# Performance work log

Hardware: AMD Instinct MI355X
Metric: run time of the kernel (lower is better)

The kernel has to match this reference:

```python
"""Two layers of a chunk-causal hybrid streaming encoder (parallel head groups:
Conformer convolution module || DSA indexer-selected sparse attention), followed
in each layer by a SwiGLU FFN, with DeepNorm post-normalisation.

Two request groups share all weights:
  (i)  x_prompt (BATCH, SEQ, D_MODEL): first SEQ frames of new streams, positions 0..SEQ-1.
  (ii) x_sample (DEC_BATCH, DEC_SEQ, D_MODEL): next DEC_SEQ frames of running streams,
       positions PAST_LEN..PAST_LEN+DEC_SEQ-1, with caches
       cache_k, cache_v   (DEPTH, DEC_BATCH, PAST_LEN, N_KV_HEADS, HEAD_DIM)  rotary-applied K, V
       cache_k_idx        (DEPTH, DEC_BATCH, PAST_LEN, IDX_DIM)               rotary-applied indexer keys
       state_conv         (DEPTH, DEC_BATCH, CONV_WIDTH-1, C_CONV)            last GLU-output rows

Returns the tuple
  (y_prompt      (BATCH, SEQ, D_MODEL),
   y_sample      (DEC_BATCH, DEC_SEQ, D_MODEL),
   new_k_p       (DEPTH, BATCH, SEQ, N_KV_HEADS, HEAD_DIM),
   new_v_p       (DEPTH, BATCH, SEQ, N_KV_HEADS, HEAD_DIM),
   new_kidx_p    (DEPTH, BATCH, SEQ, IDX_DIM),
   new_conv_p    (DEPTH, BATCH, CONV_WIDTH-1, C_CONV),
   new_k_s       (DEPTH, DEC_BATCH, DEC_SEQ, N_KV_HEADS, HEAD_DIM),
   new_v_s       (DEPTH, DEC_BATCH, DEC_SEQ, N_KV_HEADS, HEAD_DIM),
   new_kidx_s    (DEPTH, DEC_BATCH, DEC_SEQ, IDX_DIM),
   new_conv_s    (DEPTH, DEC_BATCH, CONV_WIDTH-1, C_CONV))
"""
import jax, jax.numpy as jnp
from jax import lax

D_MODEL = 1024
BATCH = 4
SEQ = 4096
DEPTH = 2
DEC_BATCH = 16
DEC_SEQ = 64
PAST_LEN = 4096

CHUNK = 64
C_CONV = D_MODEL // 2
CONV_WIDTH = 31
HEAD_DIM = 64
N_HEADS = (D_MODEL // 2) // HEAD_DIM
N_KV_HEADS = 2
GROUP = N_HEADS // N_KV_HEADS
ATTN_WIDTH = N_HEADS * HEAD_DIM
MIX_WIDTH = C_CONV + ATTN_WIDTH
N_IDX_HEADS = 8
IDX_DIM = 64
TOPK_MAX = 256
ROPE_THETA = 10000.0
QUERY_BLOCK = 128
D_FF = -(-8 * D_MODEL // (3 * 256)) * 256
IN_DIM = 2 * C_CONV + (N_HEADS + 2 * N_KV_HEADS) * HEAD_DIM + N_IDX_HEADS * IDX_DIM + IDX_DIM + N_IDX_HEADS
ALPHA = (2 * DEPTH) ** 0.25
BETA = (8 * DEPTH) ** -0.25
ATTN_SCALE = HEAD_DIM ** -0.5
IDX_SCALE = IDX_DIM ** -0.5
IDX_HEAD_SCALE = N_IDX_HEADS ** -0.5
LN_EPS = 1e-5


def layer_norm(x, g, b):
    xf = x.astype(jnp.float32)
    mu = jnp.mean(xf, axis=-1, keepdims=True)
    var = jnp.mean(jnp.square(xf - mu), axis=-1, keepdims=True)
    y = (xf - mu) * lax.rsqrt(var + LN_EPS) * g.astype(jnp.float32) + b.astype(jnp.float32)
    return y.astype(x.dtype)


def rope(x, pos):
    half = x.shape[-1] // 2
    inv = ROPE_THETA ** (-jnp.arange(half, dtype=jnp.float32) / half)
    ang = pos.astype(jnp.float32)[:, None] * inv[None, :]
    cos = jnp.cos(ang)[None, :, None, :]
    sin = jnp.sin(ang)[None, :, None, :]
    xf = x.astype(jnp.float32)
    x1, x2 = xf[..., :half], xf[..., half:]
    return jnp.concatenate([x1 * cos - x2 * sin, x2 * cos + x1 * sin], axis=-1).astype(x.dtype)


def conv_mixer(u, conv_state, conv_w, conv_b, ln_g, ln_b):
    full = jnp.concatenate([conv_state.astype(u.dtype), u], axis=1)
    y = lax.conv_general_dilated(full, conv_w[:, None, :].astype(u.dtype), window_strides=(1,),
                                 padding='VALID', dimension_numbers=('NWC', 'WIO', 'NWC'),
                                 feature_group_count=C_CONV) + conv_b
    y = jax.nn.silu(layer_norm(y, ln_g, ln_b))
    return y, full[:, -(CONV_WIDTH - 1):]


def dsa_attention(q, k, v, qi, ki, wi, q_pos, topk):
    B, T = q.shape[0], q.shape[1]
    S = k.shape[1]
    qb = min(QUERY_BLOCK, T)
    nb = T // qb
    key_chunk = jnp.arange(S, dtype=jnp.int32) // CHUNK
    ki32 = ki.astype(jnp.float32)
    bidx = jnp.arange(B)[:, None, None]

    def block(args):
        q_b, qi_b, wi_b, pos_b = args
        q_chunk = pos_b // CHUNK
        admit = key_chunk[None, :] <= q_chunk[:, None]
        dots = jnp.einsum('bqhd,bsd->bqhs', qi_b.astype(jnp.float32), ki32) * IDX_SCALE
        score = jnp.einsum('bqh,bqhs->bqs', wi_b.astype(jnp.float32), jax.nn.relu(dots))
        score = jnp.where(admit[None], score, -jnp.inf)
        _, idx = lax.top_k(score, topk)
        valid = (idx // CHUNK) <= q_chunk[None, :, None]
        kg = k[bidx, idx].astype(jnp.float32)
        vg = v[bidx, idx].astype(jnp.float32)
        qg = q_b.reshape(B, qb, N_KV_HEADS, GROUP, HEAD_DIM).astype(jnp.float32)
        logits = jnp.einsum('bqgrd,bqkgd->bqgrk', qg, kg) * ATTN_SCALE
        logits = jnp.where(valid[:, :, None, None, :], logits, -jnp.inf)
        p = jax.nn.softmax(logits, axis=-1)
        o = jnp.einsum('bqgrk,bqkgd->bqgrd', p, vg)
        return o.reshape(B, qb, ATTN_WIDTH).astype(q.dtype)

    def split(a):
        return jnp.moveaxis(a.reshape((B, nb, qb) + a.shape[2:]), 1, 0)

    out = lax.map(block, (split(q), split(qi), split(wi), q_pos.reshape(nb, qb)))
    return jnp.moveaxis(out, 0, 1).reshape(B, T, ATTN_WIDTH)


def trunk_layer(x, conv_state, k_past, v_past, ki_past,
                w_in, conv_w, conv_b, cln_g, cln_b, w_o, ln1_g, ln1_b,
                w_gate_up, w_down, ln2_g, ln2_b):
    B, T, _ = x.shape
    past = k_past.shape[1]
    pos = jnp.arange(T, dtype=jnp.int32) + past
    sizes = (C_CONV, C_CONV, ATTN_WIDTH, N_KV_HEADS * HEAD_DIM, N_KV_HEADS * HEAD_DIM,
             N_IDX_HEADS * IDX_DIM, IDX_DIM, N_IDX_HEADS)
    points = [sum(sizes[:i + 1]) for i in range(len(sizes) - 1)]
    h = x @ w_in
    a, g, q, k, v, qi, ki, wi = jnp.split(h, points, axis=-1)
    u = a * jax.nn.sigmoid(g)
    conv_out, new_conv = conv_mixer(u, conv_state, conv_w, conv_b, cln_g, cln_b)
    q = rope(q.reshape(B, T, N_HEADS, HEAD_DIM), pos)
    k = rope(k.reshape(B, T, N_KV_HEADS, HEAD_DIM), pos)
    v = v.reshape(B, T, N_KV_HEADS, HEAD_DIM)
    qi = rope(qi.reshape(B, T, N_IDX_HEADS, IDX_DIM), pos)
    ki = rope(ki[:, :, None, :], pos)[:, :, 0]
    wi = wi * IDX_HEAD_SCALE
    k_all = jnp.concatenate([k_past.astype(k.dtype), k], axis=1)
    v_all = jnp.concatenate([v_past.astype(v.dtype), v], axis=1)
    ki_all = jnp.concatenate([ki_past.astype(ki.dtype), ki], axis=1)
    topk = min(TOPK_MAX, k_all.shape[1] // 4)
    attn_out = dsa_attention(q, k_all, v_all, qi, ki_all, wi, pos, topk)
    mix = jnp.concatenate([conv_out, attn_out], axis=-1) @ w_o
    x = layer_norm(ALPHA * x + mix, ln1_g, ln1_b)
    gate, up = jnp.split(x @ w_gate_up, 2, axis=-1)
    ffn = (jax.nn.silu(gate) * up) @ w_down
    x = layer_norm(ALPHA * x + ffn, ln2_g, ln2_b)
    return x, k, v, ki, new_conv


def setup_inputs(seed: int = 0) -> dict:
    key = jax.random.key(seed)
    ks = jax.random.split(key, 20)

    def nrm(k, shape, s):
        return jax.random.normal(k, shape, jnp.float32) * s

    return {
        "x_prompt": nrm(ks[0], (BATCH, SEQ, D_MODEL), 1.0),
        "x_sample": nrm(ks[1], (DEC_BATCH, DEC_SEQ, D_MODEL), 1.0),
        "cache_k": nrm(ks[2], (DEPTH, DEC_BATCH, PAST_LEN, N_KV_HEADS, HEAD_DIM), 1.0),
        "cache_v": nrm(ks[3], (DEPTH, DEC_BATCH, PAST_LEN, N_KV_HEADS, HEAD_DIM), 1.0),
        "cache_k_idx": nrm(ks[4], (DEPTH, DEC_BATCH, PAST_LEN, IDX_DIM), 1.0),
        "state_conv": nrm(ks[5], (DEPTH, DEC_BATCH, CONV_WIDTH - 1, C_CONV), 0.5),
        "w_in": nrm(ks[6], (DEPTH, D_MODEL, IN_DIM), D_MODEL ** -0.5),
        "conv_w": nrm(ks[7], (DEPTH, CONV_WIDTH, C_CONV), CONV_WIDTH ** -0.5),
        "conv_b": nrm(ks[8], (DEPTH, C_CONV), 0.02),
        "conv_ln_g": 1.0 + nrm(ks[9], (DEPTH, C_CONV), 0.02),
        "conv_ln_b": nrm(ks[10], (DEPTH, C_CONV), 0.02),
        "w_o": nrm(ks[11], (DEPTH, MIX_WIDTH, D_MODEL), MIX_WIDTH ** -0.5 * BETA),
        "ln1_g": 1.0 + nrm(ks[12], (DEPTH, D_MODEL), 0.02),
        "ln1_b": nrm(ks[13], (DEPTH, D_MODEL), 0.02),
        "w_gate_up": nrm(ks[14], (DEPTH, D_MODEL, 2 * D_FF), D_MODEL ** -0.5),
        "w_down": nrm(ks[15], (DEPTH, D_FF, D_MODEL), D_FF ** -0.5 * BETA),
        "ln2_g": 1.0 + nrm(ks[16], (DEPTH, D_MODEL), 0.02),
        "ln2_b": nrm(ks[17], (DEPTH, D_MODEL), 0.02),
    }


def reference(x_prompt, x_sample, cache_k, cache_v, cache_k_idx, state_conv,
              w_in, conv_w, conv_b, conv_ln_g, conv_ln_b, w_o, ln1_g, ln1_b,
              w_gate_up, w_down, ln2_g, ln2_b):
    Bp = x_prompt.shape[0]
    dt = x_prompt.dtype
    empty_kv = jnp.zeros((Bp, 0, N_KV_HEADS, HEAD_DIM), dt)
    empty_ki = jnp.zeros((Bp, 0, IDX_DIM), dt)
    zero_conv = jnp.zeros((Bp, CONV_WIDTH - 1, C_CONV), dt)
    hp, hs = x_prompt, x_sample
    kp, vp, kip, cp = [], [], [], []
    ksl, vsl, kisl, csl = [], [], [], []
    for l in range(DEPTH):
        w = (w_in[l], conv_w[l], conv_b[l], conv_ln_g[l], conv_ln_b[l], w_o[l],
             ln1_g[l], ln1_b[l], w_gate_up[l], w_down[l], ln2_g[l], ln2_b[l])
        hp, k1, v1, ki1, c1 = trunk_layer(hp, zero_conv, empty_kv, empty_kv, empty_ki, *w)
        hs, k2, v2, ki2, c2 = trunk_layer(hs, state_conv[l], cache_k[l], cache_v[l], cache_k_idx[l], *w)
        kp.append(k1); vp.append(v1); kip.append(ki1); cp.append(c1)
        ksl.append(k2); vsl.append(v2); kisl.append(ki2); csl.append(c2)
    return (hp, hs,
            jnp.stack(kp), jnp.stack(vp), jnp.stack(kip), jnp.stack(cp),
            jnp.stack(ksl), jnp.stack(vsl), jnp.stack(kisl), jnp.stack(csl))
```

## Files before the change

kernel.hip:

```cpp
#include <hip/hip_runtime.h>
#include <hip/hip_cooperative_groups.h>
#include <cstdio>
#include <cstdint>
namespace cg = cooperative_groups;

#ifndef DUP_PART
#define DUP_PART 0
#endif
#ifndef MK_COOP
#define MK_COOP 1
#endif

typedef unsigned short bf16_t;
typedef short bf16x8 __attribute__((ext_vector_type(8)));
typedef float f32x4 __attribute__((ext_vector_type(4)));
typedef float f32x16 __attribute__((ext_vector_type(16)));
typedef unsigned u32x4 __attribute__((ext_vector_type(4)));

constexpr int DM = 1024, TP = 16384, TSM = 1024, TT = TP + TSM;
constexpr int NIN = 2376, NINP = 2560, DFF = 2816, NGU = 5632;
constexpr int NTHR = 512, NQ = 8;
constexpr int SP = 4096, SS = 4160;
constexpr int LDS_BYTES = NQ * SS * 4 + NQ * 256 * 2;
constexpr float ALPHA = 1.4142135623730951f;
constexpr float LN_EPS = 1e-5f;

constexpr size_t O_YP = 0, O_YS = 16777216, O_KP = 17825792, O_VP = 22020096, O_KIP = 26214400, O_CP = 28311552,
                 O_KS = 28434432, O_VS = 28696576, O_KIS = 28958720, O_CS = 29089792;

struct Params {
    const float *x_prompt, *x_sample, *cache_k, *cache_v, *cache_ki, *state_conv;
    const float *w_in, *conv_w, *conv_b, *cln_g, *cln_b, *w_o, *ln1_g, *ln1_b, *w_gu, *w_dn, *ln2_g, *ln2_b;
    float* out;
    bf16_t *win_t, *wo_t, *wgu_t, *wdn_t;
    float2* trig;
    bf16_t *kp, *vp, *kip, *ks, *vs, *kis;
    bf16_t* ab;
    float* F;
    bf16_t *act, *u, *q, *qi;
    float* wi;
    unsigned* bar;
};

typedef const __attribute__((address_space(4))) Params KP;
__device__ __forceinline__ KP& kparams() { KP* k = (KP*)__builtin_amdgcn_kernarg_segment_ptr(); asm volatile("" : "+s"(k)); return *k; }
__device__ __forceinline__ unsigned pk_bf16(float lo, float hi) { unsigned r; asm volatile("v_cvt_pk_bf16_f32 %0, %1, %2" : "=v"(r) : "v"(lo), "v"(hi)); return r; }
__device__ __forceinline__ float bf_lo(unsigned v) { return __uint_as_float(v << 16); }
__device__ __forceinline__ float bf_hi(unsigned v) { return __uint_as_float(v & 0xffff0000u); }
__device__ __forceinline__ int opaque_tid() { int t = threadIdx.x; asm volatile("" : "+v"(t)); return t; }
__device__ __forceinline__ unsigned tokey(float f) { unsigned u = __float_as_uint(f); return (u & 0x80000000u) ? ~u : (u | 0x80000000u); }
__device__ __forceinline__ float sigmoidf_(float x) { return 1.0f / (1.0f + __expf(-x)); }

__device__ __forceinline__ int perm_in(int n) {
    const int tile = n >> 8, bj = (n >> 7) & 1, wc = (n >> 5) & 3, i = n & 31;
    if (tile < 4) { const int ch = 128 * tile + 32 * wc + i; return bj ? 512 + ch : ch; }
    if (tile < 6) return 1024 + ((tile - 4) * 4 + wc) * 64 + i + 32 * bj;
    if (tile == 6) return (wc < 2) ? 1536 + wc * 64 + i + 32 * bj : 1664 + 64 * bj + 32 * (wc - 2) + i;
    if (tile < 9) return 1792 + ((tile - 7) * 4 + wc) * 64 + i + 32 * bj;
    if (wc == 0) return 2304 + i + 32 * bj;
    if (wc == 1 && bj == 0 && i < 8) return 2368 + i;
    return -1;
}
__device__ __forceinline__ int perm_gu(int n) { const int tile = n >> 8, bj = (n >> 7) & 1, w = n & 127; const int ch = 128 * tile + w; return bj ? DFF + ch : ch; }

template <int MODE>
__device__ __forceinline__ void transpose_tiles(const float* __restrict__ W, bf16_t* __restrict__ Wt, int K, int N, int Np, float* lds0, int& cursor) {
    const int tk = K >> 6, tn = Np >> 6, nt = tk * tn, tid5 = opaque_tid(), vb = tid5 >> 8, tid = tid5 & 255;
    float* lds = lds0 + vb * (64 * 65);
    const int VG = 2 * (int)gridDim.x;
    int f0 = 2 * (int)blockIdx.x - cursor; if (f0 < 0) f0 += VG;
    int f1 = 2 * (int)blockIdx.x + 1 - cursor; if (f1 < 0) f1 += VG;
    cursor = (cursor + nt) % VG;
    const int fmin = f0 < f1 ? f0 : f1, first = vb ? f1 : f0;
    for (int it = 0; fmin + it * VG < nt; ++it) {
// ... 41 lines not shown
        transpose_tiles<1>(p.w_in + (size_t)l * DM * NIN, p.win_t + (size_t)l * NINP * DM, DM, NIN, NINP, (float*)lds, cursor);
        transpose_tiles<0>(p.w_o + (size_t)l * DM * DM, p.wo_t + (size_t)l * DM * DM, DM, DM, DM, (float*)lds, cursor);
        transpose_tiles<2>(p.w_gu + (size_t)l * DM * NGU, p.wgu_t + (size_t)l * NGU * DM, DM, NGU, NGU, (float*)lds, cursor);
        transpose_tiles<0>(p.w_dn + (size_t)l * DFF * DM, p.wdn_t + (size_t)l * DM * DFF, DFF, DM, DM, (float*)lds, cursor);
    }
    __syncthreads();
    convert_chunks(p.x_prompt, p.ab, 1, TP * 128, TP * 128);
    convert_chunks(p.x_sample, p.ab + (size_t)TP * DM, 1, TSM * 128, TSM * 128);
    convert_cache(p, 0);
    for (int i = blockIdx.x * NTHR + opaque_tid(); i < SS * 32; i += gridDim.x * NTHR) {
        const int pos = i >> 5, f = i & 31;
        const float inv = exp2f(-(float)f * (13.287712379549449f / 32.0f));
        const float angf = (float)pos * inv;
        const double rev = (double)angf * 0.15915494309189535;
        const double fr = rev - __builtin_rint(rev);
        const float ang = (float)(fr * 6.283185307179586);
        p.trig[i] = make_float2(__cosf(ang), __sinf(ang));
    }
}

namespace pg8 {
#define PG8_LAS __attribute__((address_space(3)))
typedef unsigned short bf16_t;
typedef short bf16x8 __attribute__((ext_vector_type(8)));
typedef float f32x4 __attribute__((ext_vector_type(4)));
typedef unsigned u32x4 __attribute__((ext_vector_type(4)));
constexpr int BM = 256, BK = 64, HALF = 128, HTB = HALF * BK * 2  , STAGE_BYTES = 8 * HTB, NXCD = 8, WGM = 8;

__host__ __device__ __forceinline__ int lds_byte(int r, int c) { const int st = (r >> 4) * 2 + (c >> 5), rr = r & 15, cc = c & 31, ob = rr * 64 + cc * 2; return st * 1024 + (ob ^ (((ob >> 9) & 1) << 5)); }
__host__ __device__ __forceinline__ void stage_rc(int b, int& R, int& C) { const int st = b / 1024, sb = b % 1024, swz = sb ^ (((sb >> 9) & 1) << 5); R = (st >> 1) * 16 + swz / 64; C = (st & 1) * 32 + (swz % 64) / 2; }
__host__ __device__ __forceinline__ int perm32(int rho) { const int n = rho >> 4, i = rho & 15; return 8 * (i >> 2) + 4 * n + (i & 3); }

struct Unit { int pm, pn; };
struct Gemm { const bf16_t* A; const bf16_t* Bt; int M, N, K; };

struct StaticOrder {
    int nM, nN, nwg, G, c;
    __host__ __device__ void init(int M, int N, int G_, int c_) { nM = M / BM; nN = N / BM; nwg = nM * nN; G = G_; c = c_; }
    __host__ __device__ bool next(int i, Unit& u) const {
        const long L = (long)i * G + c; if (L >= nwg) return false;
        int wgid = (int)L; { const int q = nwg / NXCD, r = nwg % NXCD, xcd = wgid % NXCD, off = wgid / NXCD; wgid = (xcd < r ? xcd * (q + 1) : r * (q + 1) + (xcd - r) * q) + off; }
        const int nig = WGM * nN, gid = wgid / nig, fm = gid * WGM, gsz = (nM - fm) < WGM ? (nM - fm) : WGM;
        u.pm = fm + ((wgid % nig) % gsz); u.pn = (wgid % nig) / gsz; return true;
    }
    __device__ __forceinline__ void a_ready(const Unit&) const {}
    __device__ __forceinline__ void done(const Unit&) const {}
};

__device__ __forceinline__ unsigned cvt_pk_bf16(float lo, float hi) { unsigned r; asm volatile("v_cvt_pk_bf16_f32 %0, %1, %2" : "=v"(r) : "v"(lo), "v"(hi)); return r; }
template <class Epi, class Sched, bool ALIGN_EPI = false, bool SP2 = false>
__device__ __forceinline__ void gemm_phase(PG8_LAS unsigned char* lds, const Gemm g, const Sched& S, const Epi& E) {
    const int tid = opaque_tid(), wid = __builtin_amdgcn_readfirstlane(tid >> 6), lane = tid & 63, wr = wid >> 2, wc = wid & 3, fr = lane & 15, fq = lane >> 4;
    const int K = g.K, nt = K / BK;
    unsigned voffA[2], voffB[2];
#pragma unroll
    for (int i = 0; i < 2; ++i) { int R, C; stage_rc(tid * 16 + i * 8192, R, C); const int Rb = Epi::PERM ? ((R & ~31) + perm32(R & 31)) : R;
        voffA[i] = (unsigned)(R * K + C) * 2u; voffB[i] = (unsigned)(Rb * K + C) * 2u; }
    const size_t kstep = (size_t)(BK * 2);
    const size_t hstep = (size_t)HALF * K * 2;
    const size_t tstep = 2 * hstep;
    const unsigned ldsw = (unsigned)wid * 1024u;
    const int aoff = lds_byte(wr * 64 + fr, fq * 8), boff = lds_byte(wc * 32 + fr, fq * 8);
#define PG8_SA(b, h) (((b) * 2 + (h)) * HTB)
#define PG8_SB(b, h) ((4 + (b) * 2 + (h)) * HTB)
#define PG8_STAGE(bufoff, gbase, voff) do { _Pragma("unroll") for (int _i = 0; _i < 2; ++_i) \
        __builtin_amdgcn_global_load_lds((const unsigned*)((const char*)(gbase) + (voff)[_i]), (PG8_LAS unsigned*)(lds + (bufoff) + ldsw + _i * 8192), 16, 0, 0); } while (0)
#define PG8_LDA(dst, b, h) do { _Pragma("unroll") for (int m = 0; m < 4; ++m) _Pragma("unroll") for (int k = 0; k < 2; ++k) dst[m][k] = *(const PG8_LAS bf16x8*)(lds + PG8_SA(b, h) + aoff + m * 2048 + k * 1024); } while (0)
#define PG8_LDB(dst, b, h) do { _Pragma("unroll") for (int n = 0; n < 2; ++n) _Pragma("unroll") for (int k = 0; k < 2; ++k) dst[n][k] = *(const PG8_LAS bf16x8*)(lds + PG8_SB(b, h) + boff + n * 2048 + k * 1024); } while (0)
#define PG8_MMA(ai, bj, At, Bt) do { __builtin_amdgcn_s_setprio(1); _Pragma("unroll") for (int m = 0; m < 4; ++m) _Pragma("unroll") for (int n = 0; n < 2; ++n) _Pragma("unroll") for (int k = 0; k < 2; ++k) \
        acc[ai][bj][m][n] = __builtin_amdgcn_mfma_f32_16x16x32_bf16(Bt[n][k], At[m][k], acc[ai][bj][m][n], 0, 0, 0); __builtin_amdgcn_s_setprio(0); } while (0)
#define PG8_WAIT_V(n) asm volatile("s_waitcnt vmcnt(" #n ")" ::: "memory")
#define PG8_WAIT_L(n) asm volatile("s_waitcnt lgkmcnt(" #n ")" ::: "memory")
#define PG8_BAR __builtin_amdgcn_s_barrier()
#define PG8_SCHED __builtin_amdgcn_sched_barrier(0)
    Unit cur, nxt; int ui = 0;
    if (!S.next(0, cur)) return;
    f32x4 acc[2][2][4][2];
#pragma unroll
    for (int a = 0; a < 2; ++a)
#pragma unroll
        for (int b = 0; b < 2; ++b)
#pragma unroll
            for (int m = 0; m < 4; ++m)
#pragma unroll
                for (int n = 0; n < 2; ++n) acc[a][b][m][n] = (f32x4){0.f, 0.f, 0.f, 0.f};
    bf16x8 At[4][2], B0[2][2], B1[2][2];
// ... 237 lines not shown
            for (int n = 0; n < 2; ++n) {
                float a[4];
#pragma unroll
                for (int j = 0; j < 4; ++j) { const float g = acc[ai][0][m][n][j]; a[j] = g * sigmoidf_(g) * acc[ai][1][m][n][j]; }
                uint2 w; w.x = pk_bf16(a[0], a[1]); w.y = pk_bf16(a[2], a[3]);
                *(uint2*)(p.act + (size_t)row * DFF + 128 * u.pn + 32 * wc + n * 16 + fq * 4) = w;
            }
        }
    }
};
struct EpiDn {
    static constexpr bool PERM = false, AFTER_DRAIN = false;
    int pad_;
    __device__ __forceinline__ void operator()(const AccT& acc, const pg8::Unit& u, int wr, int wc, int fr, int fq) const {
        KP& p = kparams();
#pragma unroll
        for (int ai = 0; ai < 2; ++ai)
#pragma unroll
        for (int m = 0; m < 4; ++m) {
            float* fo = p.F + (size_t)(u.pm * 256 + ai * 128 + wr * 64 + m * 16 + fr) * DM;
#pragma unroll
            for (int bj = 0; bj < 2; ++bj)
#pragma unroll
            for (int n = 0; n < 2; ++n) {
                const int c = u.pn * 256 + bj * 128 + wc * 32 + n * 16 + fq * 4;
                const float4 x = *(const float4*)(fo + c);
                const pg8::f32x4 a = acc[ai][bj][m][n];
                *(float4*)(fo + c) = make_float4(ALPHA * x.x + a[0], ALPHA * x.y + a[1], ALPHA * x.z + a[2], ALPHA * x.w + a[3]);
            }
        }
    }
};
template <class Epi>
__device__ __forceinline__ void gemm_run(const bf16_t* A, const bf16_t* Bt, int N, int K, unsigned char* lds, const Epi& e) {
    pg8::Gemm g; g.A = A; g.Bt = Bt; g.M = TT; g.N = N; g.K = K;
    pg8::StaticOrder S; S.init(TT, N, (int)gridDim.x, (int)blockIdx.x);
    pg8::gemm_phase<Epi, pg8::StaticOrder, true, true>((PG8_LAS unsigned char*)lds, g, S, e);
}

__device__ __forceinline__ void ln_phase(KP& p, int l, int which) {
    const int tid = opaque_tid(), lane = tid & 63, wid = tid >> 6;
    const float* g = (which == 1 ? p.ln1_g : p.ln2_g) + l * DM;
    const float* bb = (which == 1 ? p.ln1_b : p.ln2_b) + l * DM;
    const bool fin = (which == 2 && l == 1);
    for (int row = blockIdx.x * 8 + wid; row < TT; row += gridDim.x * 8) {
        float* fr = p.F + (size_t)row * DM;
        float4 v[4];
        float s = 0.f;
#pragma unroll
        for (int i = 0; i < 4; ++i) { v[i] = *(const float4*)(fr + i * 256 + lane * 4); s += (v[i].x + v[i].y) + (v[i].z + v[i].w); }
#pragma unroll
        for (int o = 32; o >= 1; o >>= 1) s += __shfl_xor(s, o);
        const float mean = s * (1.0f / 1024.0f);
        float q = 0.f;
#pragma unroll
        for (int i = 0; i < 4; ++i) { const float a = v[i].x - mean, b = v[i].y - mean, c = v[i].z - mean, d = v[i].w - mean; q += (a * a + b * b) + (c * c + d * d); }
#pragma unroll
        for (int o = 32; o >= 1; o >>= 1) q += __shfl_xor(q, o);
        const float rstd = rsqrtf(q * (1.0f / 1024.0f) + LN_EPS);
#pragma unroll
        for (int i = 0; i < 4; ++i) {
            const int c = i * 256 + lane * 4;
            const float4 gg = *(const float4*)(g + c), be = *(const float4*)(bb + c);
            const float4 o = make_float4((v[i].x - mean) * rstd * gg.x + be.x, (v[i].y - mean) * rstd * gg.y + be.y, (v[i].z - mean) * rstd * gg.z + be.z, (v[i].w - mean) * rstd * gg.w + be.w);
            if (fin) *(float4*)(p.out + (size_t)row * DM + c) = o;
            else {
                *(float4*)(fr + c) = o;
                uint2 w; w.x = pk_bf16(o.x, o.y); w.y = pk_bf16(o.z, o.w);
                *(uint2*)(p.ab + (size_t)row * DM + c) = w;
            }
        }
    }
}

__device__ __forceinline__ void conv_unit(KP& p, int l, int cu, unsigned char* lds) {
    const int tid5 = opaque_tid(), hb = tid5 >> 8, tid = tid5 & 255, lane = tid & 63, wid = tid >> 6;
    const int row0 = cu * 16;
    bool isS; int b, t0, pos; tok_decode(row0, isS, b, t0, pos);
    const int seq_row0 = row0 - t0, tb = t0 + 8 * hb;
    unsigned* xs = (unsigned*)(lds + hb * 40960);
    float* red = (float*)(lds + 81920 + hb * 512);
    const unsigned* ug = (const unsigned*)p.u;
    __syncthreads();
    {
        const int nneg = tb < 30 ? 30 - tb : 0;
#pragma unroll
        for (int i = 0; i < 38; ++i) {
            const int tok = tb - 30 + i;
            const int tokc = tok < 0 ? 0 : tok;
            unsigned v = ug[(size_t)(seq_row0 + tokc) * 256 + tid];
            if (i < 30 && i < nneg) {
                v = 0u;
                if (isS) { const float2 s = *(const float2*)(p.state_conv + ((size_t)(l * 16 + b) * 30 + (30 + tok)) * 512 + 2 * tid); v = pk_bf16(s.x, s.y); }
            }
            xs[i * 256 + tid] = v;
        }
    }
    float cw0[31], cw1[31];
#pragma unroll
    for (int w = 0; w < 31; ++w) { const float2 c = *(const float2*)(p.conv_w + ((size_t)l * 31 + w) * 512 + 2 * tid); cw0[w] = c.x; cw1[w] = c.y; }
    const float2 cb = *(const float2*)(p.conv_b + l * 512 + 2 * tid);
#pragma unroll 2
    for (int t = 0; t < 8; ++t) {
        float a0 = cb.x, a1 = cb.y;
        const unsigned* xr = xs + t * 256 + tid;
#pragma unroll
        for (int w = 0; w < 31; ++w) { const unsigned v = xr[w * 256]; a0 += bf_lo(v) * cw0[w]; a1 += bf_hi(v) * cw1[w]; }
        float s = a0 + a1, q = a0 * a0 + a1 * a1;
#pragma unroll
        for (int o = 32; o >= 1; o >>= 1) { s += __shfl_xor(s, o); q += __shfl_xor(q, o); }
        if (lane == 0) { red[(wid * 8 + t) * 2] = s; red[(wid * 8 + t) * 2 + 1] = q; }
        xs[t * 256 + tid] = pk_bf16(a0, a1);
    }
    __syncthreads();
    const float2 lg = *(const float2*)(p.cln_g + l * 512 + 2 * tid);
    const float2 lb = *(const float2*)(p.cln_b + l * 512 + 2 * tid);
#pragma unroll 4
    for (int t = 0; t < 8; ++t) {
        const float s = (red[t * 2] + red[(8 + t) * 2]) + (red[(16 + t) * 2] + red[(24 + t) * 2]);
        const float q = (red[t * 2 + 1] + red[(8 + t) * 2 + 1]) + (red[(16 + t) * 2 + 1] + red[(24 + t) * 2 + 1]);
        const float mean = s * (1.0f / 512.0f);
        const float var = fmaxf(q * (1.0f / 512.0f) - mean * mean, 0.f);
        const float rstd = rsqrtf(var + LN_EPS);
        const unsigned v = xs[t * 256 + tid];
        float a = (bf_lo(v) - mean) * rstd * lg.x + lb.x, c = (bf_hi(v) - mean) * rstd * lg.y + lb.y;
        a = a * sigmoidf_(a); c = c * sigmoidf_(c);
        *(unsigned*)(p.ab + (size_t)(row0 + 8 * hb + t) * DM + 2 * tid) = pk_bf16(a, c);
    }
    __syncthreads();
}

__device__ __forceinline__ void attn_unit(KP& p, int isS, int b, int t0, unsigned char* lds) {
    const int tid = opaque_tid(), lane = tid & 63, wid = tid >> 6, r = lane & 31, hh = lane >> 5;
    unsigned* sc = (unsigned*)lds;
    unsigned short* idxl = (unsigned short*)(lds + NQ * SS * 4) + wid * 256;
    const int row0 = isS ? TP + b * 64 + t0 : b * 4096 + t0;
    const int S = isS ? SS : ((t0 >> 6) + 1) * 64;
    const bf16_t* KI = isS ? p.kis + (size_t)b * SS * 64 : p.kip + (size_t)b * SP * 64;
    const bf16_t* Kc = isS ? p.ks + (size_t)b * SS * 128 : p.kp + (size_t)b * SP * 128;
    const bf16_t* Vc = isS ? p.vs + (size_t)b * SS * 128 : p.vp + (size_t)b * SP * 128;
    __syncthreads();
    {
        bf16x8 qf[2][4];
#pragma unroll
        for (int gq = 0; gq < 2; ++gq)
#pragma unroll
            for (int ks = 0; ks < 4; ++ks) qf[gq][ks] = *(const bf16x8*)(p.qi + (size_t)(row0 + 4 * gq + (r >> 3)) * 512 + (r & 7) * 64 + ks * 16 + hh * 8);
        float w[8][4];
#pragma unroll
        for (int q = 0; q < 8; ++q) { const float4 t = *(const float4*)(p.wi + (size_t)(row0 + q) * 8 + 4 * hh); w[q][0] = t.x; w[q][1] = t.y; w[q][2] = t.z; w[q][3] = t.w; }
        const int ntile = S >> 5;
        auto ldk = [&](int kt, bf16x8 (&kf)[4]) {
            const bf16_t* kr = KI + (size_t)(kt * 32 + r) * 64 + hh * 8;
#pragma unroll
            for (int ks = 0; ks < 4; ++ks) kf[ks] = *(const bf16x8*)(kr + ks * 16);
        };
        auto comp = [&](int kt, const bf16x8 (&kf)[4]) {
#pragma unroll
            for (int gq = 0; gq < 2; ++gq) {
                f32x16 d;
#pragma unroll
                for (int i = 0; i < 16; ++i) d[i] = 0.f;
#pragma unroll
                for (int ks = 0; ks < 4; ++ks) d = __builtin_amdgcn_mfma_f32_32x32x16_bf16(qf[gq][ks], kf[ks], d, 0, 0, 0);
                float s[4];
#pragma unroll
                for (int q = 0; q < 4; ++q) {
                    const float* wq = w[4 * gq + q];
                    s[q] = (wq[0] * fmaxf(d[4 * q], 0.f) + wq[1] * fmaxf(d[4 * q + 1], 0.f)) + (wq[2] * fmaxf(d[4 * q + 2], 0.f) + wq[3] * fmaxf(d[4 * q + 3], 0.f));
                    s[q] += __shfl_xor(s[q], 32);
                    s[q] += 0.0f;
                }
                const float a0 = hh ? s[2] : s[0], a1 = hh ? s[3] : s[1];
                sc[(4 * gq + hh * 2) * SS + kt * 32 + r] = tokey(a0);
                sc[(4 * gq + hh * 2 + 1) * SS + kt * 32 + r] = tokey(a1);
            }
        };
        bf16x8 ka[4], kb[4];
        int kt = wid;
        if (kt < ntile) ldk(kt, ka);
        for (; kt < ntile; kt += 16) {
            if (kt + 8 < ntile) ldk(kt + 8, kb);
            comp(kt, ka);
            if (kt + 16 < ntile) ldk(kt + 16, ka);
            if (kt + 8 < ntile) comp(kt + 8, kb);
        }
    }
    __syncthreads();
    const int Ksel = S < 256 ? S : 256;
    for (int rep = 0; rep < (DUP_PART == 2 ? 2 : 1); ++rep)
    if (S <= 256) {
        for (int i = lane; i < S; i += 64) idxl[i] = (unsigned short)i;
    } else {
        unsigned key[65];
        const unsigned* myr = sc + wid * SS;
        const int nslot = S >> 6;
#pragma unroll
        for (int s = 0; s < 65; ++s) key[s] = (s < nslot) ? myr[s * 64 + lane] : 0u;
        unsigned P = 0; bool exact = false;
        for (int bit = 31; bit >= 0; --bit) {
            const unsigned C = P | (1u << bit);
            int cnt = 0;
#pragma unroll
            for (int sg = 0; sg < 13; ++sg) {
                if (sg * 5 < nslot) {
#pragma unroll
                    for (int s = sg * 5; s < sg * 5 + 5; ++s) cnt += __builtin_popcountll(__ballot(key[s] >= C));
                }
            }
            if (cnt >= 256) { P = C; if (cnt == 256) { exact = true; break; } }
        }
        const unsigned Tg = exact ? P - 1u : P;
        const unsigned long long lt = (1ull << lane) - 1ull;
        int base = 0;
#pragma unroll
        for (int sg = 0; sg < 13; ++sg) {
            if (sg * 5 < nslot) {
#pragma unroll
                for (int s = sg * 5; s < sg * 5 + 5; ++s) {
                    const bool g = key[s] > Tg;
                    const unsigned long long m = __ballot(g);
                    if (g) idxl[base + __builtin_popcountll(m & lt)] = (unsigned short)(s * 64 + lane);
                    base += __builtin_popcountll(m);
                }
            }
        }
        const int need = 256 - base;
        if (need > 0) {
            int tb = 0;
#pragma unroll
            for (int s = 0; s < 65; ++s) {
                const bool e = (key[s] == Tg) && (s < nslot);
                const unsigned long long m = __ballot(e);
                const int rk = tb + __builtin_popcountll(m & lt);
                if (e && rk < need) idxl[base + rk] = (unsigned short)(s * 64 + lane);
                tb += __builtin_popcountll(m);
            }
        }
    }
    __syncthreads();
    const int row = row0 + wid;
    float* Pl = (float*)(sc + wid * SS);
    for (int rep = 0; rep < (DUP_PART == 3 ? 2 : 1); ++rep) {
    {
        bf16x8 qa[8];
#pragma unroll
        for (int ks = 0; ks < 8; ++ks) {
            const int kk = ks * 16 + hh * 8, g = kk >> 6, d = kk & 63;
            const bool valid = (r < 8) && ((r >> 2) == g);
            bf16x8 z;
#pragma unroll
            for (int j = 0; j < 8; ++j) z[j] = 0;
            qa[ks] = valid ? *(const bf16x8*)(p.q + (size_t)row * 512 + r * 64 + d) : z;
        }
        auto ldq = [&](int tile, bf16x8 (&kf)[8]) {
            const int key = tile * 32 + r;
            const int id = (key < Ksel) ? (int)idxl[key] : 0;
            const bf16_t* kr = Kc + (size_t)id * 128 + hh * 8;
#pragma unroll
            for (int ks = 0; ks < 8; ++ks) kf[ks] = *(const bf16x8*)(kr + ks * 16);
        };
        auto cmq = [&](int tile, const bf16x8 (&kf)[8]) {
            const int key = tile * 32 + r;
            f32x16 d;
#pragma unroll
            for (int i = 0; i < 16; ++i) d[i] = 0.f;
#pragma unroll
            for (int ks = 0; ks < 8; ++ks) d = __builtin_amdgcn_mfma_f32_32x32x16_bf16(qa[ks], kf[ks], d, 0, 0, 0);
            const bool ok = key < Ksel;
            *(float4*)(Pl + key * 8 + 4 * hh) = make_float4(ok ? d[0] : -INFINITY, ok ? d[1] : -INFINITY, ok ? d[2] : -INFINITY, ok ? d[3] : -INFINITY);
        };
        bf16x8 ka[8], kb[8];
        ldq(0, ka);
#pragma unroll 1
        for (int tile = 0; tile < 8; tile += 2) {
            ldq(tile + 1, kb);
            cmq(tile, ka);
            if (tile + 2 < 8) ldq(tile + 2, ka);
            cmq(tile + 1, kb);
        }
    }
    {
        float lg[8][4];
#pragma unroll
        for (int tile = 0; tile < 8; ++tile) { const float4 t = *(const float4*)(Pl + (tile * 32 + r) * 8 + 4 * hh); lg[tile][0] = t.x; lg[tile][1] = t.y; lg[tile][2] = t.z; lg[tile][3] = t.w; }
#pragma unroll
        for (int i = 0; i < 4; ++i) {
            float mx = lg[0][i];
#pragma unroll
            for (int tile = 1; tile < 8; ++tile) mx = fmaxf(mx, lg[tile][i]);
#pragma unroll
            for (int o = 16; o >= 1; o >>= 1) mx = fmaxf(mx, __shfl_xor(mx, o));
            float sm = 0.f;
#pragma unroll
            for (int tile = 0; tile < 8; ++tile) { lg[tile][i] = exp2f(lg[tile][i] - mx); sm += lg[tile][i]; }
#pragma unroll
            for (int o = 16; o >= 1; o >>= 1) sm += __shfl_xor(sm, o);
            const float inv = 1.0f / sm;
#pragma unroll
            for (int tile = 0; tile < 8; ++tile) lg[tile][i] *= inv;
        }
#pragma unroll
        for (int tile = 0; tile < 8; ++tile) *(float4*)(Pl + (tile * 32 + r) * 8 + 4 * hh) = make_float4(lg[tile][0], lg[tile][1], lg[tile][2], lg[tile][3]);
    }
    }
    __syncthreads();
    {
        const int sub = lane & 15, kq = lane >> 4, g = sub >> 3;
        typedef float f32x2 __attribute__((ext_vector_type(2)));
        f32x2 acc[4][4];
        for (int rep = 0; rep < (DUP_PART == 4 ? 2 : 1); ++rep) {
#pragma unroll
        for (int h = 0; h < 4; ++h)
#pragma unroll
            for (int i = 0; i < 4; ++i) acc[h][i] = (f32x2){0.f, 0.f};
        auto ldv = [&](int k0, u32x4 (&v)[8]) {
#pragma unroll
            for (int j = 0; j < 8; ++j) { const int id = idxl[k0 + 4 * j + kq]; v[j] = *(const u32x4*)(Vc + (size_t)id * 128 + sub * 8); }
        };
        auto cmv = [&](int k0, const u32x4 (&v)[8]) {
#pragma unroll
            for (int j = 0; j < 8; ++j) {
                const float4 pp = *(const float4*)(Pl + (k0 + 4 * j + kq) * 8 + 4 * g);
                const float ph[4] = {pp.x, pp.y, pp.z, pp.w};
#pragma unroll
                for (int i = 0; i < 4; ++i) {
                    const f32x2 vv = (f32x2){bf_lo(v[j][i]), bf_hi(v[j][i])};
#pragma unroll
                    for (int h = 0; h < 4; ++h) acc[h][i] += vv * ph[h];
                }
            }
        };
        u32x4 va[8], vb[8];
        ldv(0, va);
#pragma unroll 1
        for (int k0 = 0; k0 < Ksel; k0 += 64) {
            if (k0 + 32 < Ksel) ldv(k0 + 32, vb);
            cmv(k0, va);
            if (k0 + 64 < Ksel) ldv(k0 + 64, va);
            if (k0 + 32 < Ksel) cmv(k0 + 32, vb);
        }
        }
#pragma unroll
        for (int h = 0; h < 4; ++h)
#pragma unroll
            for (int i = 0; i < 4; ++i) {
                float x = acc[h][i].x, y = acc[h][i].y;
                x += __shfl_xor(x, 16); y += __shfl_xor(y, 16);
                x += __shfl_xor(x, 32); y += __shfl_xor(y, 32);
                acc[h][i] = (f32x2){x, y};
            }
        if (kq == 0) {
#pragma unroll
            for (int h = 0; h < 4; ++h) {
                u32x4 w;
                w.x = pk_bf16(acc[h][0].x, acc[h][0].y); w.y = pk_bf16(acc[h][1].x, acc[h][1].y);
                w.z = pk_bf16(acc[h][2].x, acc[h][2].y); w.w = pk_bf16(acc[h][3].x, acc[h][3].y);
                *(u32x4*)(p.ab + (size_t)row * DM + 512 + (4 * g + h) * 64 + (sub & 7) * 8) = w;
            }
        }
    }
}

__device__ __forceinline__ void mixer_unit(KP& p, int l, int pair, int u, unsigned char* lds) {
    if (u < 544) {
        int isS, b, t0;
        if (u < 32) { isS = 1; b = 4 * pair + (u >> 3); t0 = (u & 7) * 8; }
        else { const int j = u - 32; isS = 0; b = pair; t0 = (63 - (j >> 3)) * 64 + (j & 7) * 8; }
        attn_unit(p, isS, b, t0, lds);
    } else { const int j = u - 544; conv_unit(p, l, (j < 256) ? pair * 256 + j : 1024 + pair * 16 + (j - 256), lds); }
}
__device__ __forceinline__ void mixer_phase(KP& p, int l, unsigned char* lds) {
    const int G = gridDim.x;
    const bool fast = (G == 256);
    const int x = blockIdx.x & 7, jb = blockIdx.x >> 3, rb = (x & 1) * 32 + jb;
    const int nrd = fast ? 13 : (4 * 816 + G - 1) / G;
    for (int rd = 0; rd < nrd; ++rd) {
        int pair, u; bool valid;
        if (fast) { u = rd * 64 + ((rd & 1) ? (63 - rb) : rb); pair = x >> 1; valid = u < 816; }
        else { const int i = rd * G + (int)blockIdx.x; valid = i < 4 * 816; pair = i / 816; u = i - pair * 816; }
        if (valid) mixer_unit(p, l, pair, u, lds);
    }
// ... 41 lines not shown
        if (nloc == 0u) { xcd_barrier_complete(bar, b.x, nloc, nx); b.st[0] = nloc; b.st[1] = nx; }
        const unsigned old = xb_add(&bar[XB_XSUB(b.x)], 1u);
        const unsigned gen = old / nloc;
        if (old + 1u == (gen + 1u) * nloc) {
            __builtin_amdgcn_fence(__ATOMIC_RELEASE, "agent");
            asm volatile("s_waitcnt vmcnt(0)" ::: "memory");
            const unsigned og = xb_add(&bar[XB_TOP], 1u);
            const unsigned tg = og / nx;
            if (og + 1u == (tg + 1u) * nx) xb_add(&bar[XB_TOPGEN], 1u);
            else XB_SPIN(xb_ld(&bar[XB_TOPGEN]) == tg, bar);
            __builtin_amdgcn_fence(__ATOMIC_ACQUIRE, "agent");
            xb_add(&bar[XB_XGEN(b.x)], 1u);
            asm volatile("s_waitcnt vmcnt(0)" ::: "memory");
        } else {
            XB_SPIN(xb_ld(&bar[XB_XGEN(b.x)]) == gen, bar);
            __builtin_amdgcn_fence(__ATOMIC_ACQUIRE, "agent");
            asm volatile("s_waitcnt vmcnt(0)" ::: "memory");
        }
    }
    __syncthreads();
}

__device__ __forceinline__ void run_phase(KP& p, int ph, unsigned char* lds) {
#ifndef TEST_K
    if (ph == 0) { phase0(p, lds); return; }
#else
    if (TEST_K == 7) { phase0(p, lds); return; }
#endif
    const int l = (ph - 1) / 7, k = (ph - 1) % 7;
#ifdef TEST_K
    if (k != TEST_K) return;
#endif
    switch (k) {
        case 0: { EpiIn e{l}; gemm_run(p.ab, p.win_t + (size_t)l * NINP * DM, NINP, DM, lds, e); } break;
        case 1: mixer_phase(p, l, lds); break;
        case 2: { EpiWo e{l}; gemm_run(p.ab, p.wo_t + (size_t)l * DM * DM, DM, DM, lds, e); } break;
        case 3: ln_phase(p, l, 1); if (l == 0) convert_cache(p, 1); break;
        case 4: { EpiGu e{0}; gemm_run(p.ab, p.wgu_t + (size_t)l * NGU * DM, NGU, DM, lds, e); } break;
        case 5: { EpiDn e{0}; gemm_run(p.act, p.wdn_t + (size_t)l * DM * DFF, DM, DFF, lds, e); } break;
        case 6: ln_phase(p, l, 2); break;
    }
}

__global__ void __launch_bounds__(512, 2) mk(Params p, int ph_lo, int ph_hi) {
    extern __shared__ __attribute__((aligned(16))) unsigned char lds[];
#if MK_COOP
    volatile unsigned* st = (volatile unsigned*)(lds + LDS_BYTES);
    if (threadIdx.x == 0) { st[0] = 0u; st[1] = 0u; st[2] = 0u; st[3] = 0u; }
    __syncthreads();
    XcdBarrier xb = xcd_barrier_post(kparams().bar, st);
#endif
    for (int ph = ph_lo; ph < ph_hi; ++ph) {
        int reps = 1;
#ifdef DUP_K
        if (ph > 0 && (ph - 1) % 7 == DUP_K) reps = 2;
        if (ph == 0 && DUP_K == 7) reps = 2;
#endif
        for (int rp = 0; rp < reps; ++rp) { run_phase(kparams(), ph, lds); __syncthreads(); }
#if MK_COOP
        if (ph + 1 < ph_hi) xcd_barrier(xb);
#endif
    }
}

static inline size_t al256(size_t x) { return (x + 255) & ~(size_t)255; }

extern "C" void kernel_launch(void* const* d_in, const int* in_sizes, int n_in, void* d_out, int out_size, void* d_ws, size_t ws_size, hipStream_t stream) {
    static int grid = 0;
    if (grid == 0) {
        int dev = 0, cus = 0, per_cu = 0;
        hipGetDevice(&dev);
        hipDeviceGetAttribute(&cus, hipDeviceAttributeMultiprocessorCount, dev);
        if (hipFuncSetAttribute((const void*)mk, hipFuncAttributeMaxDynamicSharedMemorySize, LDS_BYTES + 16) != hipSuccess) { fprintf(stderr, "hipFuncSetAttribute failed\n"); grid = -1; return; }
        hipOccupancyMaxActiveBlocksPerMultiprocessor(&per_cu, (const void*)mk, NTHR, LDS_BYTES + 16);
        if (per_cu < 1) { fprintf(stderr, "occupancy query says %d\n", per_cu); grid = -1; return; }
        if (per_cu > 1) per_cu = 1;
        grid = cus * per_cu;
        fprintf(stderr, "grid %d (cus %d x %d)\n", grid, cus, per_cu);
    }
    if (grid < 0) return;
    Params p{};
    const float* const* in = (const float* const*)d_in;
    p.x_prompt = in[0]; p.x_sample = in[1]; p.cache_k = in[2]; p.cache_v = in[3]; p.cache_ki = in[4]; p.state_conv = in[5];
    p.w_in = in[6]; p.conv_w = in[7]; p.conv_b = in[8]; p.cln_g = in[9]; p.cln_b = in[10]; p.w_o = in[11]; p.ln1_g = in[12]; p.ln1_b = in[13];
    p.w_gu = in[14]; p.w_dn = in[15]; p.ln2_g = in[16]; p.ln2_b = in[17];
    p.out = (float*)d_out;
    unsigned char* w = (unsigned char*)d_ws; size_t off = 0;
    auto take = [&](size_t bytes) { unsigned char* r = w + off; off = al256(off + bytes); return r; };
    p.win_t = (bf16_t*)take((size_t)2 * NINP * DM * 2);
    p.wo_t = (bf16_t*)take((size_t)2 * DM * DM * 2);
    p.wgu_t = (bf16_t*)take((size_t)2 * NGU * DM * 2);
    p.wdn_t = (bf16_t*)take((size_t)2 * DM * DFF * 2);
    p.trig = (float2*)take((size_t)SS * 32 * 8);
    p.kp = (bf16_t*)take((size_t)4 * SP * 128 * 2); p.vp = (bf16_t*)take((size_t)4 * SP * 128 * 2); p.kip = (bf16_t*)take((size_t)4 * SP * 64 * 2);
    p.ks = (bf16_t*)take((size_t)16 * SS * 128 * 2); p.vs = (bf16_t*)take((size_t)16 * SS * 128 * 2); p.kis = (bf16_t*)take((size_t)16 * SS * 64 * 2);
    p.ab = (bf16_t*)take((size_t)TT * DM * 2);
    p.F = (float*)take((size_t)TT * DM * 4);
    unsigned char* big = take((size_t)TT * DFF * 2);
    p.act = (bf16_t*)big;
    p.u = (bf16_t*)big; p.q = (bf16_t*)(big + (size_t)TT * 512 * 2); p.qi = (bf16_t*)(big + (size_t)2 * TT * 512 * 2); p.wi = (float*)(big + (size_t)3 * TT * 512 * 2);
    p.bar = (unsigned*)take((size_t)XCD_BAR_WORDS * 4);
    if (off > ws_size) { fprintf(stderr, "workspace too small: need %zu have %zu\n", off, ws_size); return; }
#if MK_COOP
    if (hipMemsetAsync(p.bar, 0, (size_t)XCD_BAR_WORDS * 4, stream) != hipSuccess) { fprintf(stderr, "memset failed\n"); return; }
    int lo = 0, hi = 15;
    void* args[] = {&p, &lo, &hi};
    hipError_t e = hipLaunchCooperativeKernel((const void*)mk, dim3(grid), dim3(NTHR), args, LDS_BYTES + 16, stream);
    if (e != hipSuccess) fprintf(stderr, "cooperative launch failed: %s (grid %d)\n", hipGetErrorString(e), grid);
#else
    for (int ph = 0; ph < 15; ++ph) hipLaunchKernelGGL(mk, dim3(grid), dim3(NTHR), LDS_BYTES + 16, stream, p, ph, ph + 1);
#endif
}
```

Baseline: 2.490 ms.

## Split-K the sample-token tail of Wo and down GEMMs; deepen attention prefetch

```diff
diff --git a/kernel.hip b/kernel.hip
--- a/kernel.hip
+++ b/kernel.hip
@@ -40,6 +40,7 @@
     bf16_t *act, *u, *q, *qi;
     float* wi;
     unsigned* bar;
+    float* part;
 };
 
 typedef const __attribute__((address_space(4))) Params KP;
@@ -147,7 +148,7 @@
 __host__ __device__ __forceinline__ int perm32(int rho) { const int n = rho >> 4, i = rho & 15; return 8 * (i >> 2) + 4 * n + (i & 3); }
 
 struct Unit { int pm, pn; };
-struct Gemm { const bf16_t* A; const bf16_t* Bt; int M, N, K; };
+struct Gemm { const bf16_t* A; const bf16_t* Bt; int M, N, K, Kl; };
 
 struct StaticOrder {
     int nM, nN, nwg, G, c;
@@ -166,7 +167,7 @@
 template <class Epi, class Sched, bool ALIGN_EPI = false, bool SP2 = false>
 __device__ __forceinline__ void gemm_phase(PG8_LAS unsigned char* lds, const Gemm g, const Sched& S, const Epi& E) {
     const int tid = opaque_tid(), wid = __builtin_amdgcn_readfirstlane(tid >> 6), lane = tid & 63, wr = wid >> 2, wc = wid & 3, fr = lane & 15, fq = lane >> 4;
-    const int K = g.K, nt = K / BK;
+    const int K = g.K, nt = g.Kl / BK;
     unsigned voffA[2], voffB[2];
 #pragma unroll
     for (int i = 0; i < 2; ++i) { int R, C; stage_rc(tid * 16 + i * 8192, R, C); const int Rb = Epi::PERM ? ((R & ~31) + perm32(R & 31)) : R;
@@ -470,10 +471,45 @@
     }
 };
 template <class Epi>
-__device__ __forceinline__ void gemm_run(const bf16_t* A, const bf16_t* Bt, int N, int K, unsigned char* lds, const Epi& e) {
-    pg8::Gemm g; g.A = A; g.Bt = Bt; g.M = TT; g.N = N; g.K = K;
-    pg8::StaticOrder S; S.init(TT, N, (int)gridDim.x, (int)blockIdx.x);
+__device__ __forceinline__ void gemm_run(const bf16_t* A, const bf16_t* Bt, int M, int N, int K, unsigned char* lds, const Epi& e) {
+    pg8::Gemm g; g.A = A; g.Bt = Bt; g.M = M; g.N = N; g.K = K; g.Kl = K;
+    pg8::StaticOrder S; S.init(M, N, (int)gridDim.x, (int)blockIdx.x);
     pg8::gemm_phase<Epi, pg8::StaticOrder, true, true>((PG8_LAS unsigned char*)lds, g, S, e);
+}
+struct OneUnit {
+    int has; pg8::Unit u;
+    __device__ __forceinline__ bool next(int i, pg8::Unit& o) const { if (i != 0 || !has) return false; o = u; return true; }
+    __device__ __forceinline__ void a_ready(const pg8::Unit&) const {}
+    __device__ __forceinline__ void done(const pg8::Unit&) const {}
+};
+struct EpiPart {
+    static constexpr bool PERM = false, AFTER_DRAIN = false;
+    float* dst;
+    __device__ __forceinline__ void operator()(const AccT& acc, const pg8::Unit& u, int wr, int wc, int fr, int fq) const {
+#pragma unroll
+        for (int ai = 0; ai < 2; ++ai)
+#pragma unroll
+        for (int m = 0; m < 4; ++m) {
+            float* fo = dst + (size_t)(u.pm * 256 + ai * 128 + wr * 64 + m * 16 + fr) * DM;
+#pragma unroll
+            for (int bj = 0; bj < 2; ++bj)
+#pragma unroll
+            for (int n = 0; n < 2; ++n) {
+                const pg8::f32x4 a = acc[ai][bj][m][n];
+                *(float4*)(fo + u.pn * 256 + bj * 128 + wc * 32 + n * 16 + fq * 4) = make_float4(a[0], a[1], a[2], a[3]);
+            }
+        }
+    }
+};
+__device__ __forceinline__ void gemm_tail(KP& p, const bf16_t* A, const bf16_t* Bt, int K, int nsplit, unsigned char* lds) {
+    const int c = blockIdx.x, nitems = 16 * nsplit;
+    const int item = c < nitems ? c : 0, tile = item / nsplit, sl = item - tile * nsplit;
+    int k0, kl;
+    if (K == DM) { k0 = 256 * sl; kl = 256; } else { k0 = 384 * sl; kl = (sl == nsplit - 1) ? 512 : 384; }
+    pg8::Gemm g; g.A = A + (size_t)TP * K + k0; g.Bt = Bt + k0; g.M = TSM; g.N = DM; g.K = K; g.Kl = kl;
+    OneUnit S; S.has = c < nitems; S.u.pm = tile >> 2; S.u.pn = tile & 3;
+    EpiPart e; e.dst = p.part + (size_t)sl * TSM * DM;
+    pg8::gemm_phase<EpiPart, OneUnit, false, true>((PG8_LAS unsigned char*)lds, g, S, e);
 }
 
 __device__ __forceinline__ void ln_phase(KP& p, int l, int which) {
@@ -486,7 +522,21 @@
         float4 v[4];
         float s = 0.f;
 #pragma unroll
-        for (int i = 0; i < 4; ++i) { v[i] = *(const float4*)(fr + i * 256 + lane * 4); s += (v[i].x + v[i].y) + (v[i].z + v[i].w); }
+        for (int i = 0; i < 4; ++i) v[i] = *(const float4*)(fr + i * 256 + lane * 4);
+        if (row >= TP) {
+            const int nsp = (which == 1) ? 4 : 7;
+            const float* pr = p.part + (size_t)(row - TP) * DM;
+#pragma unroll
+            for (int i = 0; i < 4; ++i) {
+                float4 x = v[i];
+                if (which == 1 && l == 0) x = *(const float4*)(p.x_sample + (size_t)(row - TP) * DM + i * 256 + lane * 4);
+                float4 a = make_float4(ALPHA * x.x, ALPHA * x.y, ALPHA * x.z, ALPHA * x.w);
+                for (int sp = 0; sp < nsp; ++sp) { const float4 q = *(const float4*)(pr + (size_t)sp * TSM * DM + i * 256 + lane * 4); a.x += q.x; a.y += q.y; a.z += q.z; a.w += q.w; }
+                v[i] = a;
+            }
+        }
+#pragma unroll
+        for (int i = 0; i < 4; ++i) s += (v[i].x + v[i].y) + (v[i].z + v[i].w);
 #pragma unroll
         for (int o = 32; o >= 1; o >>= 1) s += __shfl_xor(s, o);
         const float mean = s * (1.0f / 1024.0f);
@@ -519,6 +569,7 @@
     unsigned* xs = (unsigned*)(lds + hb * 40960);
     float* red = (float*)(lds + 81920 + hb * 512);
     const unsigned* ug = (const unsigned*)p.u;
+    for (int rep = 0; rep < (DUP_PART == 5 ? 2 : 1); ++rep) {
     __syncthreads();
     {
         const int nneg = tb < 30 ? 30 - tb : 0;
@@ -566,6 +617,7 @@
         *(unsigned*)(p.ab + (size_t)(row0 + 8 * hb + t) * DM + 2 * tid) = pk_bf16(a, c);
     }
     __syncthreads();
+    }
 }
 
 __device__ __forceinline__ void attn_unit(KP& p, int isS, int b, int t0, unsigned char* lds) {
@@ -614,14 +666,22 @@
                 sc[(4 * gq + hh * 2 + 1) * SS + kt * 32 + r] = tokey(a1);
             }
         };
-        bf16x8 ka[4], kb[4];
+        for (int rep = 0; rep < (DUP_PART == 1 ? 2 : 1); ++rep) {
+        bf16x8 k0[4], k1[4], k2[4], k3[4];
         int kt = wid;
-        if (kt < ntile) ldk(kt, ka);
-        for (; kt < ntile; kt += 16) {
-            if (kt + 8 < ntile) ldk(kt + 8, kb);
-            comp(kt, ka);
-            if (kt + 16 < ntile) ldk(kt + 16, ka);
-            if (kt + 8 < ntile) comp(kt + 8, kb);
+        if (kt < ntile) ldk(kt, k0);
+        if (kt + 8 < ntile) ldk(kt + 8, k1);
+        if (kt + 16 < ntile) ldk(kt + 16, k2);
+        for (; kt < ntile; kt += 32) {
+            if (kt + 24 < ntile) ldk(kt + 24, k3);
+            comp(kt, k0);
+            if (kt + 32 < ntile) ldk(kt + 32, k0);
+            if (kt + 8 < ntile) comp(kt + 8, k1);
+            if (kt + 40 < ntile) ldk(kt + 40, k1);
+            if (kt + 16 < ntile) comp(kt + 16, k2);
+            if (kt + 48 < ntile) ldk(kt + 48, k2);
+            if (kt + 24 < ntile) comp(kt + 24, k3);
+        }
         }
     }
     __syncthreads();
@@ -676,7 +736,6 @@
             }
         }
     }
-    __syncthreads();
     const int row = row0 + wid;
     float* Pl = (float*)(sc + wid * SS);
     for (int rep = 0; rep < (DUP_PART == 3 ? 2 : 1); ++rep) {
@@ -708,15 +767,14 @@
             const bool ok = key < Ksel;
             *(float4*)(Pl + key * 8 + 4 * hh) = make_float4(ok ? d[0] : -INFINITY, ok ? d[1] : -INFINITY, ok ? d[2] : -INFINITY, ok ? d[3] : -INFINITY);
         };
-        bf16x8 ka[8], kb[8];
-        ldq(0, ka);
-#pragma unroll 1
-        for (int tile = 0; tile < 8; tile += 2) {
-            ldq(tile + 1, kb);
-            cmq(tile, ka);
-            if (tile + 2 < 8) ldq(tile + 2, ka);
-            cmq(tile + 1, kb);
-        }
+        bf16x8 k0[8], k1[8], k2[8], k3[8];
+        ldq(0, k0); ldq(1, k1); ldq(2, k2);
+        ldq(3, k3); cmq(0, k0);
+        ldq(4, k0); cmq(1, k1);
+        ldq(5, k1); cmq(2, k2);
+        ldq(6, k2); cmq(3, k3);
+        ldq(7, k3); cmq(4, k0);
+        cmq(5, k1); cmq(6, k2); cmq(7, k3);
     }
     {
         float lg[8][4];
@@ -742,16 +800,15 @@
         for (int tile = 0; tile < 8; ++tile) *(float4*)(Pl + (tile * 32 + r) * 8 + 4 * hh) = make_float4(lg[tile][0], lg[tile][1], lg[tile][2], lg[tile][3]);
     }
     }
-    __syncthreads();
     {
         const int sub = lane & 15, kq = lane >> 4, g = sub >> 3;
         typedef float f32x2 __attribute__((ext_vector_type(2)));
         f32x2 acc[4][4];
+#pragma unroll
+        for (int h = 0; h < 4; ++h)
+#pragma unroll
+            for (int i = 0; i < 4; ++i) acc[h][i] = (f32x2){0.f, 0.f};
         for (int rep = 0; rep < (DUP_PART == 4 ? 2 : 1); ++rep) {
-#pragma unroll
-        for (int h = 0; h < 4; ++h)
-#pragma unroll
-            for (int i = 0; i < 4; ++i) acc[h][i] = (f32x2){0.f, 0.f};
         auto ldv = [&](int k0, u32x4 (&v)[8]) {
 #pragma unroll
             for (int j = 0; j < 8; ++j) { const int id = idxl[k0 + 4 * j + kq]; v[j] = *(const u32x4*)(Vc + (size_t)id * 128 + sub * 8); }
@@ -769,14 +826,20 @@
                 }
             }
         };
-        u32x4 va[8], vb[8];
-        ldv(0, va);
+        u32x4 v0[8], v1[8], v2[8], v3[8];
+        ldv(0, v0);
+        if (32 < Ksel) ldv(32, v1);
+        if (64 < Ksel) ldv(64, v2);
 #pragma unroll 1
-        for (int k0 = 0; k0 < Ksel; k0 += 64) {
-            if (k0 + 32 < Ksel) ldv(k0 + 32, vb);
-            cmv(k0, va);
-            if (k0 + 64 < Ksel) ldv(k0 + 64, va);
-            if (k0 + 32 < Ksel) cmv(k0 + 32, vb);
+        for (int k0 = 0; k0 < Ksel; k0 += 128) {
+            if (k0 + 96 < Ksel) ldv(k0 + 96, v3);
+            cmv(k0, v0);
+            if (k0 + 128 < Ksel) ldv(k0 + 128, v0);
+            if (k0 + 32 < Ksel) cmv(k0 + 32, v1);
+            if (k0 + 160 < Ksel) ldv(k0 + 160, v1);
+            if (k0 + 64 < Ksel) cmv(k0 + 64, v2);
+            if (k0 + 192 < Ksel) ldv(k0 + 192, v2);
+            if (k0 + 96 < Ksel) cmv(k0 + 96, v3);
         }
         }
 #pragma unroll
@@ -786,6 +849,7 @@
                 float x = acc[h][i].x, y = acc[h][i].y;
                 x += __shfl_xor(x, 16); y += __shfl_xor(y, 16);
                 x += __shfl_xor(x, 32); y += __shfl_xor(y, 32);
+                if (DUP_PART == 4) { x *= 0.5f; y *= 0.5f; }
                 acc[h][i] = (f32x2){x, y};
             }
         if (kq == 0) {
@@ -893,12 +957,12 @@
     if (k != TEST_K) return;
 #endif
     switch (k) {
-        case 0: { EpiIn e{l}; gemm_run(p.ab, p.win_t + (size_t)l * NINP * DM, NINP, DM, lds, e); } break;
+        case 0: { EpiIn e{l}; gemm_run(p.ab, p.win_t + (size_t)l * NINP * DM, TT, NINP, DM, lds, e); } break;
         case 1: mixer_phase(p, l, lds); break;
-        case 2: { EpiWo e{l}; gemm_run(p.ab, p.wo_t + (size_t)l * DM * DM, DM, DM, lds, e); } break;
+        case 2: { EpiWo e{l}; gemm_run(p.ab, p.wo_t + (size_t)l * DM * DM, TP, DM, DM, lds, e); __syncthreads(); gemm_tail(p, p.ab, p.wo_t + (size_t)l * DM * DM, DM, 4, lds); } break;
         case 3: ln_phase(p, l, 1); if (l == 0) convert_cache(p, 1); break;
-        case 4: { EpiGu e{0}; gemm_run(p.ab, p.wgu_t + (size_t)l * NGU * DM, NGU, DM, lds, e); } break;
-        case 5: { EpiDn e{0}; gemm_run(p.act, p.wdn_t + (size_t)l * DM * DFF, DM, DFF, lds, e); } break;
+        case 4: { EpiGu e{0}; gemm_run(p.ab, p.wgu_t + (size_t)l * NGU * DM, TT, NGU, DM, lds, e); } break;
+        case 5: { EpiDn e{0}; gemm_run(p.act, p.wdn_t + (size_t)l * DM * DFF, TP, DM, DFF, lds, e); __syncthreads(); gemm_tail(p, p.act, p.wdn_t + (size_t)l * DM * DFF, DFF, 7, lds); } break;
         case 6: ln_phase(p, l, 2); break;
     }
 }
@@ -961,6 +1025,7 @@
     p.act = (bf16_t*)big;
     p.u = (bf16_t*)big; p.q = (bf16_t*)(big + (size_t)TT * 512 * 2); p.qi = (bf16_t*)(big + (size_t)2 * TT * 512 * 2); p.wi = (float*)(big + (size_t)3 * TT * 512 * 2);
     p.bar = (unsigned*)take((size_t)XCD_BAR_WORDS * 4);
+    p.part = (float*)take((size_t)7 * TSM * DM * 4);
     if (off > ws_size) { fprintf(stderr, "workspace too small: need %zu have %zu\n", off, ws_size); return; }
 #if MK_COOP
     if (hipMemsetAsync(p.bar, 0, (size_t)XCD_BAR_WORDS * 4, stream) != hipSuccess) { fprintf(stderr, "memset failed\n"); return; }
```

After: 2.304 ms. 1.08x faster.
